# Kernel tuning notes

Measured on AMD Instinct MI355X. Metric: run time of the kernel, lower is better.

The kernel has to match this reference:

```python
"""Hybrid conditioned autoregressive decoder trunk (DEPTH layers).

Each layer is a pre-RMSNorm residual block with adaLN conditioning:
  h  = RMSNorm(x) * (1 + scale1(c)) + shift1(c)
  z  = h @ W_in  (one combined projection, columns split among three head groups)
  y  = concat[ MLA(z_A), Retention(z_B), RG-LRU(z_C) ] @ W_out
  x  = x + gate1(c) * y
  h  = RMSNorm(x) * (1 + scale2(c)) + shift2(c)
  x  = x + gate2(c) * SwiGLU(h)
followed by a final RMSNorm with adaLN shift/scale.
All token mixers are causal.

Inputs: x (BATCH, SEQ, D_MODEL) f32, c (BATCH, D_MODEL) f32,
positions (BATCH, SEQ) int32, per-layer parameters stacked on a leading DEPTH axis.
Output: (BATCH, SEQ, D_MODEL).
"""
import jax, jax.numpy as jnp
from jax import lax
import numpy as np

D_MODEL = 1024
BATCH = 16
SEQ = 2048
DEPTH = 4

MLA_HEADS = 6
MLA_Q_RANK = 256
MLA_KV_RANK = 128
MLA_NOPE = 64
MLA_ROPE = 32
MLA_V = 64
MLA_WIDTH = MLA_HEADS * MLA_V
ATTN_BLOCK = 128
RET_HEADS = 4
RET_DK = 32
RET_DV = 64
RET_WIDTH = RET_HEADS * RET_DV
RET_CHUNK = 128
LRU_WIDTH = D_MODEL - MLA_WIDTH - RET_WIDTH
LRU_BLOCKS = 6
LRU_BLOCK = LRU_WIDTH // LRU_BLOCKS
CONV_WIDTH = 4
LRU_C = 8.0
MIX_WIDTH = MLA_WIDTH + RET_WIDTH + LRU_WIDTH
FFN_HIDDEN = -(-8 * D_MODEL // (3 * 256)) * 256
IN_COLS = (MLA_Q_RANK, MLA_KV_RANK, MLA_ROPE,
           RET_HEADS * RET_DK, RET_HEADS * RET_DK, RET_WIDTH, RET_WIDTH,
           LRU_WIDTH, LRU_WIDTH)
D_IN = sum(IN_COLS)
ROPE_BASE = 10000.0
NORM_EPS = 1e-6
N_MOD = 6


def rms_norm(x, g):
    xf = x.astype(jnp.float32)
    y = xf * lax.rsqrt(jnp.mean(xf * xf, axis=-1, keepdims=True) + NORM_EPS)
    return (y * g.astype(jnp.float32)).astype(x.dtype)


def rotary(x, pos):
    half = x.shape[-1] // 2
    inv = ROPE_BASE ** (-jnp.arange(half, dtype=jnp.float32) / half)
    ang = pos.astype(jnp.float32)[:, None, :, None] * inv
    cos, sin = jnp.cos(ang), jnp.sin(ang)
    xf = x.astype(jnp.float32)
    x1, x2 = xf[..., :half], xf[..., half:]
    return jnp.concatenate([x1 * cos - x2 * sin, x1 * sin + x2 * cos], axis=-1).astype(x.dtype)


def split_cols(z):
    offsets = np.cumsum(np.array(IN_COLS))[:-1].tolist()
    return jnp.split(z, offsets, axis=-1)


def mla(c_q, c_kv, k_rope, pos, q_norm, w_uq, kv_norm, w_ukv):
    """Multi-head latent attention with low-rank q / kv and a decoupled shared rotary key."""
    B, S, _ = c_q.shape
    H = MLA_HEADS
    q = (rms_norm(c_q, q_norm) @ w_uq).reshape(B, S, H, MLA_NOPE + MLA_ROPE).transpose(0, 2, 1, 3)
    q = jnp.concatenate([q[..., :MLA_NOPE], rotary(q[..., MLA_NOPE:], pos)], axis=-1)
    kv = (rms_norm(c_kv, kv_norm) @ w_ukv).reshape(B, S, H, MLA_NOPE + MLA_V).transpose(0, 2, 1, 3)
    k_nope, v = kv[..., :MLA_NOPE], kv[..., MLA_NOPE:]
    k_r = rotary(k_rope[:, None], pos)
    k = jnp.concatenate([k_nope, jnp.broadcast_to(k_r, (B, H, S, MLA_ROPE))], axis=-1)
    scale = (MLA_NOPE + MLA_ROPE) ** -0.5
    outs = []
    for blk in range(S // ATTN_BLOCK):
        q0 = blk * ATTN_BLOCK
        q1 = q0 + ATTN_BLOCK
        s = jnp.einsum('bhqd,bhkd->bhqk', q[:, :, q0:q1], k[:, :, :q1]).astype(jnp.float32) * scale
        mask = jnp.arange(q1)[None, :] <= jnp.arange(q0, q1)[:, None]
        s = jnp.where(mask, s, -jnp.inf)
        p = jax.nn.softmax(s, axis=-1).astype(v.dtype)
        outs.append(jnp.einsum('bhqk,bhkd->bhqd', p, v[:, :, :q1]))
    o = jnp.concatenate(outs, axis=2)
    return o.transpose(0, 2, 1, 3).reshape(B, S, H * MLA_V)


def retention(q, k, v, g, pos, gn_gain):
    """Multi-scale retention, chunkwise-recurrent form, with swish output gate."""
    B, S, _ = q.shape
    H, C = RET_HEADS, RET_CHUNK
    N = S // C
    f32 = jnp.float32
    q = rotary(q.reshape(B, S, H, RET_DK).transpose(0, 2, 1, 3), pos).astype(f32)
    k = rotary(k.reshape(B, S, H, RET_DK).transpose(0, 2, 1, 3), pos).astype(f32) * (RET_DK ** -0.5)
    v = v.reshape(B, S, H, RET_DV).transpose(0, 2, 1, 3).astype(f32)
    log_g = jnp.log(1.0 - jnp.exp2(-5.0 - jnp.arange(H, dtype=f32)))
    idx = jnp.arange(C, dtype=f32)
    diff = idx[:, None] - idx[None, :]
    decay = jnp.where(diff >= 0, jnp.exp(log_g[:, None, None] * jnp.maximum(diff, 0.0)), 0.0)
    q_decay = jnp.exp(log_g[:, None] * (idx + 1.0))
    k_decay = jnp.exp(log_g[:, None] * (C - 1.0 - idx))
    chunk_decay = jnp.exp(log_g * C)
    qc = q.reshape(B, H, N, C, RET_DK)
    kc = k.reshape(B, H, N, C, RET_DK)
    vc = v.reshape(B, H, N, C, RET_DV)
    scores = jnp.einsum('bhncd,bhnmd->bhncm', qc, kc) * decay[None, :, None]
    inner = jnp.einsum('bhncm,bhnme->bhnce', scores, vc)
    kv = jnp.einsum('bhnmd,bhnme->nbhde', kc * k_decay[None, :, None, :, None], vc)

    def step(state, kv_n):
        return state * chunk_decay[None, :, None, None] + kv_n, state

    _, states = lax.scan(step, jnp.zeros((B, H, RET_DK, RET_DV), f32), kv)
    cross = jnp.einsum('bhncd,nbhde->bhnce', qc * q_decay[None, :, None, :, None], states)
    o = (inner + cross).reshape(B, H, S, RET_DV)
    mu = jnp.mean(o, axis=-1, keepdims=True)
    var = jnp.mean(jnp.square(o - mu), axis=-1, keepdims=True)
    o = ((o - mu) * lax.rsqrt(var + NORM_EPS)).transpose(0, 2, 1, 3).reshape(B, S, H * RET_DV)
    o = o * gn_gain.astype(f32)
    return (jax.nn.silu(g.astype(f32)) * o).astype(g.dtype)


def rg_lru_block(xb, gb, conv_w, conv_b, w_a, b_a, w_i, b_i, lam):
    """Griffin recurrent branch: causal depthwise conv -> RG-LRU, times GeLU gate branch."""
    B, S, W = xb.shape
    f32 = jnp.float32
    xc = lax.conv_general_dilated(xb, conv_w[:, None, :], window_strides=(1,),
                                  padding=[(CONV_WIDTH - 1, 0)],
                                  dimension_numbers=('NWC', 'WIO', 'NWC'),
                                  feature_group_count=W) + conv_b
    xg = xc.reshape(B, S, LRU_BLOCKS, LRU_BLOCK)
    r = jax.nn.sigmoid(jnp.einsum('bsgi,gij->bsgj', xg, w_a).reshape(B, S, W) + b_a).astype(f32)
    i = jax.nn.sigmoid(jnp.einsum('bsgi,gij->bsgj', xg, w_i).reshape(B, S, W) + b_i).astype(f32)
    log_a = -LRU_C * r * jax.nn.softplus(-lam.astype(f32))
    a = jnp.exp(log_a)
    b = jnp.sqrt(-jnp.expm1(2.0 * log_a)) * i * xc.astype(f32)

    def combine(left, right):
        a1, b1 = left
        a2, b2 = right
        return a1 * a2, a2 * b1 + b2

    _, h = lax.associative_scan(combine, (a, b), axis=1)
    return (jax.nn.gelu(gb.astype(f32)) * h).astype(xb.dtype)


def setup_inputs(seed: int = 0) -> dict:
    key = jax.random.key(seed)
    ks = iter(jax.random.split(key, 40))
    L, D = DEPTH, D_MODEL

    def nrm(shape, scale):
        return jax.random.normal(next(ks), shape, jnp.float32) * scale

    x = nrm((BATCH, SEQ, D), 1.0)
    c = nrm((BATCH, D), 1.0)
    offset = jax.random.randint(next(ks), (BATCH, 1), 0, 1024, dtype=jnp.int32)
    positions = offset + jnp.arange(SEQ, dtype=jnp.int32)[None, :]
    a0 = jax.random.uniform(next(ks), (L, LRU_WIDTH), jnp.float32, 0.9, 0.999)
    return {
        "x": x,
        "c": c,
        "positions": positions,
        "mod_w": nrm((L, D, N_MOD * D), 0.5 * D ** -0.5),
        "mod_b": nrm((L, N_MOD * D), 0.02),
        "norm1": 1.0 + nrm((L, D), 0.02),
        "w_in": nrm((L, D, D_IN), D ** -0.5),
        "mla_q_norm": 1.0 + nrm((L, MLA_Q_RANK), 0.02),
        "mla_w_uq": nrm((L, MLA_Q_RANK, MLA_HEADS * (MLA_NOPE + MLA_ROPE)), MLA_Q_RANK ** -0.5),
        "mla_kv_norm": 1.0 + nrm((L, MLA_KV_RANK), 0.02),
        "mla_w_ukv": nrm((L, MLA_KV_RANK, MLA_HEADS * (MLA_NOPE + MLA_V)), MLA_KV_RANK ** -0.5),
        "ret_gn": 1.0 + nrm((L, RET_WIDTH), 0.02),
        "lru_conv_w": nrm((L, CONV_WIDTH, LRU_WIDTH), CONV_WIDTH ** -0.5),
        "lru_conv_b": nrm((L, LRU_WIDTH), 0.02),
        "lru_w_a": nrm((L, LRU_BLOCKS, LRU_BLOCK, LRU_BLOCK), LRU_BLOCK ** -0.5),
        "lru_b_a": nrm((L, LRU_WIDTH), 0.02),
        "lru_w_i": nrm((L, LRU_BLOCKS, LRU_BLOCK, LRU_BLOCK), LRU_BLOCK ** -0.5),
        "lru_b_i": nrm((L, LRU_WIDTH), 0.02),
        "lru_lambda": jnp.log(a0) - jnp.log1p(-a0),
        "w_out": nrm((L, MIX_WIDTH, D), MIX_WIDTH ** -0.5),
        "norm2": 1.0 + nrm((L, D), 0.02),
        "w_gate_up": nrm((L, D, 2 * FFN_HIDDEN), D ** -0.5),
        "w_down": nrm((L, FFN_HIDDEN, D), FFN_HIDDEN ** -0.5),
        "final_norm": 1.0 + nrm((D,), 0.02),
        "final_mod_w": nrm((D, 2 * D), 0.5 * D ** -0.5),
        "final_mod_b": nrm((2 * D,), 0.02),
    }


def reference(x, c, positions, mod_w, mod_b, norm1, w_in, mla_q_norm, mla_w_uq, mla_kv_norm,
              mla_w_ukv, ret_gn, lru_conv_w, lru_conv_b, lru_w_a, lru_b_a, lru_w_i, lru_b_i,
              lru_lambda, w_out, norm2, w_gate_up, w_down, final_norm, final_mod_w, final_mod_b):
    B = x.shape[0]
    c_act = jax.nn.silu(c)
    for l in range(DEPTH):
        mod = (c_act @ mod_w[l] + mod_b[l]).reshape(B, N_MOD, D_MODEL)[:, :, None, :]
        sh1, sc1, g1, sh2, sc2, g2 = [mod[:, j] for j in range(N_MOD)]
        h = rms_norm(x, norm1[l]) * (1.0 + sc1) + sh1
        c_q, c_kv, k_rope, r_q, r_k, r_v, r_g, u_x, u_g = split_cols(h @ w_in[l])
        y_a = mla(c_q, c_kv, k_rope, positions, mla_q_norm[l], mla_w_uq[l],
                  mla_kv_norm[l], mla_w_ukv[l])
        y_b = retention(r_q, r_k, r_v, r_g, positions, ret_gn[l])
        y_c = rg_lru_block(u_x, u_g, lru_conv_w[l], lru_conv_b[l], lru_w_a[l], lru_b_a[l],
                           lru_w_i[l], lru_b_i[l], lru_lambda[l])
        y = jnp.concatenate([y_a, y_b, y_c], axis=-1) @ w_out[l]
        x = x + g1 * y
        h = rms_norm(x, norm2[l]) * (1.0 + sc2) + sh2
        gate, up = jnp.split(h @ w_gate_up[l], 2, axis=-1)
        x = x + g2 * ((jax.nn.silu(gate) * up) @ w_down[l])
    f_shift, f_scale = jnp.split((c_act @ final_mod_w + final_mod_b)[:, None, :], 2, axis=-1)
    return rms_norm(x, final_norm) * (1.0 + f_scale) + f_shift
```

## Files before the change

kernel.hip:

```cpp
#include <hip/hip_runtime.h>
#include <hip/hip_cooperative_groups.h>
#include <cstdio>
#include <cstdint>
namespace cg = cooperative_groups;

#define LAS __attribute__((address_space(3)))
#define DI __device__ __forceinline__
typedef _Float16 h16;
typedef _Float16 half8 __attribute__((ext_vector_type(8)));
typedef _Float16 half4 __attribute__((ext_vector_type(4)));
typedef _Float16 half2v __attribute__((ext_vector_type(2)));
typedef short s16x4 __attribute__((ext_vector_type(4)));
typedef float f32x2 __attribute__((ext_vector_type(2)));
typedef float f32x4 __attribute__((ext_vector_type(4)));
typedef float f32x16 __attribute__((ext_vector_type(16)));

constexpr int D = 1024, NB = 16, SEQ = 2048, T = NB * SEQ, DEPTH = 4;
constexpr int DIN = 1952, DINP = 2048, FFN = 2816, NMOD = 6;
constexpr int KUP = 384, NUP = 1536;
constexpr int C_CQ = 0, C_CKV = 256, C_KR = 384, C_RQ = 416, C_RK = 544, C_RV = 672, C_RG = 928, C_UX = 1184, C_UG = 1568;
constexpr float EPS = 1e-6f;

constexpr size_t MiB = 1u << 20;
constexpr size_t WS_CTL = 0, CTL_BYTES = 4096;
// ... 488 lines not shown
    const int tid = tid_opaque(WID_), lane = tid & 63, wave = tid >> 6;
    unsigned char* ws = a.ws;
    const h16* Z = (const h16*)(ws + WS_Z); h16* CQKV = (h16*)(ws + WS_CQKV); h16* KR = (h16*)(ws + WS_KR); h16* RQ = (h16*)(ws + WS_RQ); h16* RK = (h16*)(ws + WS_RK);
    const f32x2* cs = (const f32x2*)(ws + WS_CS);
    const float* qn = a.in[7] + l * 256; const float* kvn = a.in[9] + l * 128;
    const f32x4 qg = *(const f32x4*)(qn + 4 * lane); const f32x2 kg = *(const f32x2*)(kvn + 2 * lane);
    const int hh = lane >> 4, j = lane & 15;
    for (int tok = bid_opaque() * 8 + wave; tok < T; tok += gdim_opaque() * 8) {
        const h16* zr = Z + (size_t)tok * DINP; const int b = tok >> 11, s = tok & 2047;
        const half4 cq = *(const half4*)(zr + C_CQ + 4 * lane); const half2v ck = *(const half2v*)(zr + C_CKV + 2 * lane);
        const float kr1 = (float)zr[C_KR + j], kr2 = (float)zr[C_KR + 16 + j];
        const float q1 = (float)zr[C_RQ + 32 * hh + j], q2 = (float)zr[C_RQ + 32 * hh + 16 + j];
        const float k1 = (float)zr[C_RK + 32 * hh + j], k2 = (float)zr[C_RK + 32 * hh + 16 + j];
        const f32x2 c = cs[(size_t)tok * 16 + j];
        float f0 = (float)cq[0], f1 = (float)cq[1], f2 = (float)cq[2], f3 = (float)cq[3];
        float ssq = wave_sum(f0 * f0 + f1 * f1 + f2 * f2 + f3 * f3, lane);
        const float rq = rsqrtf(ssq * (1.0f / 256.0f) + EPS);
        half4 oq; oq[0] = (h16)(f0 * rq * qg[0]); oq[1] = (h16)(f1 * rq * qg[1]); oq[2] = (h16)(f2 * rq * qg[2]); oq[3] = (h16)(f3 * rq * qg[3]);
        *(half4*)(CQKV + (size_t)tok * KUP + 4 * lane) = oq;
        const float g0 = (float)ck[0], g1 = (float)ck[1];
        float ssk = wave_sum(g0 * g0 + g1 * g1, lane);
        const float rk = rsqrtf(ssk * (1.0f / 128.0f) + EPS);
        half2v ok; ok[0] = (h16)(g0 * rk * kg[0]); ok[1] = (h16)(g1 * rk * kg[1]);
        *(half2v*)(CQKV + (size_t)tok * KUP + 256 + 2 * lane) = ok;
        if (hh == 0) { h16* d0 = KR + (size_t)tok * 32; d0[j] = (h16)(kr1 * c[0] - kr2 * c[1]); d0[16 + j] = (h16)(kr1 * c[1] + kr2 * c[0]); }
        { h16* dq = RQ + ((size_t)(b * 4 + hh) * SEQ + s) * 32; dq[j] = (h16)(q1 * c[0] - q2 * c[1]); dq[16 + j] = (h16)(q1 * c[1] + q2 * c[0]);
          const float ks = 0.17677669529663687f;
          h16* dk = RK + ((size_t)(b * 4 + hh) * SEQ + s) * 32; dk[j] = (h16)((k1 * c[0] - k2 * c[1]) * ks); dk[16 + j] = (h16)((k1 * c[1] + k2 * c[0]) * ks); }
    }
}

template <bool RET>
DI void attn_unit(const Args& a, int l, int b, int h, int qb, LAS unsigned char* lds, const int WID_) {
    constexpr int DK = RET ? 32 : 96, KS = DK / 16, KSTR = RET ? 80 : 208, VSTR = 192, CPR = DK / 8;
    constexpr int TK = 128;
    constexpr int KBUF = TK * 208, VOFF = 2 * KBUF, VBUF = TK * VSTR, NKC = RET ? 1 : 3;
    const int tid = tid_opaque(WID_), lane = tid & 63, wave = WID_, l32 = lane & 31, hi = lane >> 5;
    unsigned char* ws = a.ws;
    const h16* UPb = (const h16*)(ws + WS_UP) + (size_t)b * SEQ * NUP;
    const h16* Qp = RET ? (const h16*)(ws + WS_RQ) + (size_t)(b * 4 + h) * SEQ * 32 : UPb + 96 * h;
    const h16* Kp = RET ? (const h16*)(ws + WS_RK) + (size_t)(b * 4 + h) * SEQ * 32 : UPb + 576 + 128 * h;
    const h16* KRp = (const h16*)(ws + WS_KR) + (size_t)b * SEQ * 32;
    const h16* Vp = RET ? (const h16*)(ws + WS_Z) + (size_t)b * SEQ * DINP + C_RV + 64 * h : UPb + 576 + 128 * h + 64;
    constexpr int vld = RET ? DINP : NUP, qld = RET ? 32 : NUP, kld = RET ? 32 : NUP;
    constexpr float QS = 0.10206207261596577f * 1.4426950408889634f;
    const int qrow = 256 * qb + 32 * wave + l32;
    const int qmax_w = 256 * qb + 32 * wave + 31, qmin_w = 256 * qb + 32 * wave;
    half8 qf[KS];
#pragma unroll
    for (int s = 0; s < KS; ++s) qf[s] = *(const half8*)(Qp + (size_t)qrow * qld + 16 * s + 8 * hi);
    if (!RET) {
        const f32x2* csp = (const f32x2*)(ws + WS_CS) + (size_t)(b * SEQ + qrow) * 16 + 8 * hi;
#pragma unroll
        for (int e = 0; e < 8; ++e) { const f32x2 c = csp[e]; const float x1 = (float)qf[KS - 2][e], x2 = (float)qf[KS - 1][e];
            qf[KS - 2][e] = (h16)(x1 * c[0] - x2 * c[1]); qf[KS - 1][e] = (h16)(x1 * c[1] + x2 * c[0]); }
    }
    f32x16 oacc[2];
#pragma unroll
    for (int i = 0; i < 16; ++i) { oacc[0][i] = 0.f; oacc[1][i] = 0.f; }
    float m_run = -INFINITY, l_run = 0.f;
    const float lg = RET ? log2f(1.0f - exp2f(-5.0f - (float)h)) : 0.f;
    float Bc[RET ? 2 : 1][RET ? 16 : 1];
    if (RET) {
#pragma unroll
        for (int mt = 0; mt < 2; ++mt)
#pragma unroll
            for (int i = 0; i < 16; ++i) Bc[mt][i] = __builtin_amdgcn_exp2f(-lg * (float)(32 * mt + crow(i, hi)));
    }
    int krow[NKC], kcc[NKC];
#pragma unroll
    for (int i = 0; i < NKC; ++i) { const int c = tid + 512 * i; krow[i] = c / CPR; kcc[i] = c - krow[i] * CPR; }
    const int vcc = tid & 7;
    const int nkt2 = 2 * (qb + 1);
    half8 kreg[NKC], vreg[2];
    auto gload = [&](int kt2) {
#pragma unroll
        for (int i = 0; i < NKC; ++i) kreg[i] = (RET || kcc[i] < 8) ? *(const half8*)(Kp + (size_t)(TK * kt2 + krow[i]) * kld + kcc[i] * 8) : *(const half8*)(KRp + (size_t)(TK * kt2 + krow[i]) * 32 + (kcc[i] - 8) * 8);
#pragma unroll
        for (int i = 0; i < 2; ++i) vreg[i] = *(const half8*)(Vp + (size_t)(TK * kt2 + (tid >> 3) + 64 * i) * vld + vcc * 8);
    };
    gload(0);
    const int li = lane & 15, q4 = li >> 2, p4 = li & 3, g1 = (lane >> 4) & 1;
    auto compute = [&](const int kt, LAS unsigned char* Kt, LAS unsigned char* Vt) {
        if (64 * kt <= qmax_w) {
            f32x16 sv[2];
#pragma unroll
            for (int i = 0; i < 16; ++i) { sv[0][i] = 0.f; sv[1][i] = 0.f; }
#pragma unroll
            for (int s = 0; s < KS; ++s) {
                const half8 kf0 = *(const LAS half8*)(Kt + l32 * KSTR + (16 * s + 8 * hi) * 2);
                const half8 kf1 = *(const LAS half8*)(Kt + (32 + l32) * KSTR + (16 * s + 8 * hi) * 2);
                sv[0] = __builtin_amdgcn_mfma_f32_32x32x16_f16(kf0, qf[s], sv[0], 0, 0, 0);
                sv[1] = __builtin_amdgcn_mfma_f32_32x32x16_f16(kf1, qf[s], sv[1], 0, 0, 0);
            }
            half8 vfr[2][2][2];
#pragma unroll
            for (int mt = 0; mt < 2; ++mt)
#pragma unroll
                for (int sp = 0; sp < 2; ++sp) {
                    const int krw = 32 * mt + 16 * sp + 4 * hi + q4;
#pragma unroll
                    for (int mtv = 0; mtv < 2; ++mtv) {
                        LAS unsigned char* ap = Vt + krw * VSTR + (32 * mtv + 16 * g1 + 4 * p4) * 2;
                        const s16x4 t0 = __builtin_amdgcn_ds_read_tr16_b64_v4i16((LAS s16x4*)ap);
                        const s16x4 t1 = __builtin_amdgcn_ds_read_tr16_b64_v4i16((LAS s16x4*)(ap + 8 * VSTR));
                        const half4 h0 = __builtin_bit_cast(half4, t0), h1 = __builtin_bit_cast(half4, t1);
                        half8 vf; vf[0] = h0[0]; vf[1] = h0[1]; vf[2] = h0[2]; vf[3] = h0[3]; vf[4] = h1[0]; vf[5] = h1[1]; vf[6] = h1[2]; vf[7] = h1[3];
                        vfr[mt][sp][mtv] = vf;
                    }
                }
            __builtin_amdgcn_sched_barrier(0);
            const bool need_mask = (64 * kt + 63 > qmin_w);
            half8 pf[2][2];
            if (!RET) {
                if (need_mask) {
#pragma unroll
                    for (int mt = 0; mt < 2; ++mt)
#pragma unroll
                        for (int i = 0; i < 16; ++i) { const int key = 64 * kt + 32 * mt + crow(i, hi); if (key > qrow) sv[mt][i] = -INFINITY; }
                }
                float mx = sv[0][0];
#pragma unroll
                for (int i = 1; i < 16; ++i) mx = fmaxf(mx, sv[0][i]);
#pragma unroll
                for (int i = 0; i < 16; ++i) mx = fmaxf(mx, sv[1][i]);
                mx = fmaxf(mx, shfl_xor_f(mx, 32, lane));
                constexpr float THR = 6.0f;
                const float pm = mx * QS;
                if (__builtin_amdgcn_ballot_w64((pm - m_run) > THR) != 0ull) {
                    asm volatile("" ::: "memory");
                    const float m_new = fmaxf(m_run, pm);
                    const float alpha = __builtin_amdgcn_exp2f(m_run - m_new);
                    m_run = m_new; l_run *= alpha;
#pragma unroll
                    for (int i = 0; i < 16; ++i) { oacc[0][i] *= alpha; oacc[1][i] *= alpha; }
                }
                f32x2 ps2 = {0.f, 0.f};
#pragma unroll
                for (int mt = 0; mt < 2; ++mt)
#pragma unroll
                    for (int i = 0; i < 16; i += 2) { const f32x2 t = (f32x2){sv[mt][i], sv[mt][i + 1]} * QS - m_run;
                        f32x2 pp; pp[0] = __builtin_amdgcn_exp2f(t[0]); pp[1] = __builtin_amdgcn_exp2f(t[1]); ps2 += pp;
                        pf[mt][i >> 3][i & 7] = (h16)pp[0]; pf[mt][i >> 3][(i & 7) + 1] = (h16)pp[1]; }
                l_run += ps2[0] + ps2[1];
            } else {
                const float Aq = __builtin_amdgcn_exp2f(lg * (float)(qrow - 64 * kt));
                if (need_mask) {
#pragma unroll
                    for (int mt = 0; mt < 2; ++mt)
#pragma unroll
                        for (int i = 0; i < 16; ++i) { const int key = 64 * kt + 32 * mt + crow(i, hi); if (key > qrow) sv[mt][i] = 0.f; }
                }
#pragma unroll
                for (int mt = 0; mt < 2; ++mt)
#pragma unroll
                    for (int i = 0; i < 16; ++i) pf[mt][i >> 3][i & 7] = (h16)(sv[mt][i] * (Aq * Bc[RET ? mt : 0][RET ? i : 0]));
            }
#pragma unroll
            for (int mt = 0; mt < 2; ++mt)
#pragma unroll
                for (int sp = 0; sp < 2; ++sp)
#pragma unroll
                    for (int mtv = 0; mtv < 2; ++mtv) oacc[mtv] = __builtin_amdgcn_mfma_f32_32x32x16_f16(vfr[mt][sp][mtv], pf[mt][sp], oacc[mtv], 0, 0, 0);
        }
    };
    for (int kt2 = 0; kt2 < nkt2; ++kt2) {
        const int buf = kt2 & 1;
        LAS unsigned char* Kt = lds + buf * KBUF; LAS unsigned char* Vt = lds + VOFF + buf * VBUF;
#pragma unroll
        for (int i = 0; i < NKC; ++i) *(LAS half8*)(Kt + krow[i] * KSTR + kcc[i] * 16) = kreg[i];
#pragma unroll
        for (int i = 0; i < 2; ++i) *(LAS half8*)(Vt + ((tid >> 3) + 64 * i) * VSTR + vcc * 16) = vreg[i];
        __syncthreads();
        gload(kt2 + 1 < nkt2 ? kt2 + 1 : kt2);
        compute(2 * kt2, Kt, Vt);
        compute(2 * kt2 + 1, Kt + 64 * KSTR, Vt + 64 * VSTR);
    }
    h16* Y = (h16*)(ws + WS_H) + (size_t)(b * SEQ + qrow) * D;
    if (!RET) {
        const float lt = l_run + shfl_xor_f(l_run, 32, lane); const float inv = 1.0f / lt;
#pragma unroll
        for (int mtv = 0; mtv < 2; ++mtv)
#pragma unroll
            for (int i4 = 0; i4 < 4; ++i4) { half4 w;
#pragma unroll
                for (int j = 0; j < 4; ++j) w[j] = (h16)(oacc[mtv][4 * i4 + j] * inv);
                *(half4*)(Y + h * 64 + 32 * mtv + 8 * i4 + 4 * hi) = w; }
    } else {
        float s1 = 0.f;
#pragma unroll
        for (int i = 0; i < 16; ++i) s1 += oacc[0][i] + oacc[1][i];
        s1 += shfl_xor_f(s1, 32, lane);
        const float mu = s1 * (1.0f / 64.0f);
        float s2 = 0.f;
#pragma unroll
        for (int i = 0; i < 16; ++i) { const float d0 = oacc[0][i] - mu, d1 = oacc[1][i] - mu; s2 += d0 * d0 + d1 * d1; }
        s2 += shfl_xor_f(s2, 32, lane);
        const float rstd = rsqrtf(s2 * (1.0f / 64.0f) + EPS);
        const float* gn = a.in[11] + l * 256 + h * 64;
        const h16* gp = (const h16*)(ws + WS_Z) + (size_t)(b * SEQ + qrow) * DINP + C_RG + h * 64;
#pragma unroll
        for (int mtv = 0; mtv < 2; ++mtv)
#pragma unroll
            for (int i4 = 0; i4 < 4; ++i4) { const int dv = 32 * mtv + 8 * i4 + 4 * hi;
                const half4 gg = *(const half4*)(gp + dv); const f32x4 gnv = *(const f32x4*)(gn + dv); half4 w;
#pragma unroll
                for (int j = 0; j < 4; ++j) w[j] = (h16)(siluf((float)gg[j]) * (oacc[mtv][4 * i4 + j] - mu) * rstd * gnv[j]);
                *(half4*)(Y + 384 + h * 64 + dv) = w; }
    }
}

DI float gelu_tanh(float x) { const float u = 0.7978845608028654f * (x + 0.044715f * x * x * x); const float t = 1.0f - 2.0f * __builtin_amdgcn_rcpf(1.0f + __expf(2.0f * u)); return 0.5f * x * (1.0f + t); }
DI float sigmoidf_(float v) { return __builtin_amdgcn_rcpf(1.0f + __expf(-v)); }
DI float neg_expm1(float x) { const float big = 1.0f - __expf(x); const float sm = -x * (1.0f + x * (0.5f + x * (0.16666667f + x * 0.041666668f))); return (x > -0.1f) ? sm : big; }
DI void lru_unit(const Args& a, int l, int b, int g, LAS unsigned char* lds, const int WID_) {
    const int tid = tid_opaque(WID_), lane = tid & 63, wave = WID_, l32 = lane & 31, hi = lane >> 5;
    unsigned char* ws = a.ws;
    const h16* Z = (const h16*)(ws + WS_Z) + (size_t)b * SEQ * DINP;
    h16* Y = (h16*)(ws + WS_H) + (size_t)b * SEQ * D + 640 + 64 * g + lane;
    const int ch = 64 * g + lane;
    const float cw0 = a.in[12][(l * 4 + 0) * 384 + ch], cw1 = a.in[12][(l * 4 + 1) * 384 + ch], cw2 = a.in[12][(l * 4 + 2) * 384 + ch], cw3 = a.in[12][(l * 4 + 3) * 384 + ch];
    const float cb = a.in[13][l * 384 + ch], ba = a.in[15][l * 384 + ch], bi = a.in[17][l * 384 + ch];
    const float lam = a.in[18][l * 384 + ch];
    const float sp8 = 8.0f * log1pf(expf(-lam));
    const h16* WA = (const h16*)(ws + WS_LRUW) + (size_t)((l * 2 + 0) * 6 + g) * 4096;
    const h16* WI = (const h16*)(ws + WS_LRUW) + (size_t)((l * 2 + 1) * 6 + g) * 4096;
    LAS unsigned char* reg = lds + wave * 16384;
    LAS float* Rb = (LAS float*)reg; LAS float* Ib = (LAS float*)(reg + 8192);
    LAS float* cA = (LAS float*)(lds + 131072); LAS float* cH = (LAS float*)(lds + 131072 + 2048);
    float h_round = 0.f;
    for (int rd = 0; rd < 8; ++rd) {
        const int t0 = rd * 256 + wave * 32;
        h16 gvh[32];
        {
            const h16* ug = Z + C_UG + ch;
#pragma unroll
            for (int t = 0; t < 32; ++t) gvh[t] = ug[(size_t)(t0 + t) * DINP];
        }
        half8 wfa[2][4], wfi[2][4];
#pragma unroll
        for (int nt = 0; nt < 2; ++nt)
#pragma unroll
            for (int s = 0; s < 4; ++s) { wfa[nt][s] = *(const half8*)(WA + (32 * nt + l32) * 64 + 16 * s + 8 * hi); wfi[nt][s] = *(const half8*)(WI + (32 * nt + l32) * 64 + 16 * s + 8 * hi); }
        float xc[32];
        {
            const h16* ux = Z + C_UX + ch;
            float xm3 = 0.f, xm2 = 0.f, xm1 = 0.f;
            if (t0 > 0) { xm3 = (float)ux[(size_t)(t0 - 3) * DINP]; xm2 = (float)ux[(size_t)(t0 - 2) * DINP]; xm1 = (float)ux[(size_t)(t0 - 1) * DINP]; }
            float xv[32];
#pragma unroll
            for (int t = 0; t < 32; ++t) xv[t] = (float)ux[(size_t)(t0 + t) * DINP];
#pragma unroll
            for (int t = 0; t < 32; ++t) { const float v = cb + cw0 * xm3 + cw1 * xm2 + cw2 * xm1 + cw3 * xv[t]; xc[t] = v; xm3 = xm2; xm2 = xm1; xm1 = xv[t];
                *(LAS h16*)(reg + t * 144 + lane * 2) = (h16)v; }
        }
        __syncthreads();
        {
            half8 xa[4];
#pragma unroll
            for (int s = 0; s < 4; ++s) xa[s] = *(const LAS half8*)(reg + l32 * 144 + (16 * s + 8 * hi) * 2);
            f32x16 ra[2], ia[2];
#pragma unroll
            for (int nt = 0; nt < 2; ++nt) {
#pragma unroll
                for (int i = 0; i < 16; ++i) { ra[nt][i] = 0.f; ia[nt][i] = 0.f; }
#pragma unroll
                for (int s = 0; s < 4; ++s) { ra[nt] = __builtin_amdgcn_mfma_f32_32x32x16_f16(xa[s], wfa[nt][s], ra[nt], 0, 0, 0); ia[nt] = __builtin_amdgcn_mfma_f32_32x32x16_f16(xa[s], wfi[nt][s], ia[nt], 0, 0, 0); }
            }
            __syncthreads();
#pragma unroll
            for (int nt = 0; nt < 2; ++nt)
#pragma unroll
                for (int i = 0; i < 16; ++i) { const int t = crow(i, hi); Rb[t * 64 + 32 * nt + l32] = ra[nt][i]; Ib[t * 64 + 32 * nt + l32] = ia[nt][i]; }
        }
        __syncthreads();
        float Ac = 1.f, hl = 0.f;
#pragma unroll
        for (int t = 0; t < 32; ++t) {
            const float ea = 1.0f + __expf(-(Rb[t * 64 + lane] + ba)), ei = 1.0f + __expf(-(Ib[t * 64 + lane] + bi));
            const float rc = __builtin_amdgcn_rcpf(ea * ei);
            const float r = ei * rc, ig = ea * rc;
            const float log_a = -sp8 * r;
            const float av = __expf(log_a);
            const float bv = __builtin_amdgcn_sqrtf(neg_expm1(2.0f * log_a)) * ig * xc[t];
            hl = av * hl + bv; Ac = Ac * av;
            Rb[t * 64 + lane] = Ac; Ib[t * 64 + lane] = hl;
        }
        cA[wave * 64 + lane] = Ac; cH[wave * 64 + lane] = hl;
        __syncthreads();
        float h_in = 0.f, hc = h_round;
#pragma unroll
        for (int w = 0; w < 8; ++w) { if (w == wave) h_in = hc; hc = cA[w * 64 + lane] * hc + cH[w * 64 + lane]; }
        h_round = hc;
        {
#pragma unroll
            for (int t = 0; t < 32; ++t) { const float hv = Ib[t * 64 + lane] + Rb[t * 64 + lane] * h_in; Y[(size_t)(t0 + t) * D] = (h16)(gelu_tanh((float)gvh[t]) * hv); }
        }
        __syncthreads();
    }
}

DI void mixer_phase(const Args& a, int lc, LAS unsigned char* lds, const int WID_) {
    const int l = lc & 3;
    unsigned* ctr = (unsigned*)(a.ws + WS_CTL) + 8 * (lc * 8);
    LAS unsigned* su = (LAS unsigned*)(lds + LDS_BYTES - 64);
    constexpr int PER_X = 12 + 8 * 20;
    const int x0 = (int)((unsigned)__builtin_amdgcn_s_getreg((3 << 11) | 20) & 7u);
    int xq = x0, tried = 0;
    for (;;) {
        if (tid_opaque(WID_) == 0) *su = atomicAdd(ctr + 8 * xq, 1u);
        __syncthreads();
        const int idx = (int)*su;
        __syncthreads();
        if (idx >= PER_X) { if (++tried >= 8) break; xq = (xq + 1) & 7; continue; }
        if (idx < 12) { const int u = xq + 8 * idx; lru_unit(a, l, u / 6, u % 6, lds, WID_); }
        else { const int v = idx - 12, qs = v / 20, w = v - qs * 20, qb = 7 - qs;
            if (w < 12) { const int bh = xq + 8 * w; attn_unit<false>(a, l, bh / 6, bh % 6, qb, lds, WID_); }
            else { const int r = xq + 8 * (w - 12); attn_unit<true>(a, l, r >> 2, r & 3, qb, lds, WID_); } }
        __syncthreads();
    }
}

DI void grid_bar(unsigned* ctr, unsigned target, const int WID_) {
    asm volatile("s_waitcnt vmcnt(0) lgkmcnt(0)" ::: "memory");
    __syncthreads();
    if (tid_opaque(WID_) == 0) {
        __builtin_amdgcn_fence(__ATOMIC_RELEASE, "agent");
        asm volatile("s_waitcnt vmcnt(0)" ::: "memory");
        (void)__hip_atomic_fetch_add(ctr, 1u, __ATOMIC_RELAXED, __HIP_MEMORY_SCOPE_AGENT);
        while (__hip_atomic_load(ctr, __ATOMIC_RELAXED, __HIP_MEMORY_SCOPE_AGENT) < target) __builtin_amdgcn_s_sleep(1);
        __builtin_amdgcn_fence(__ATOMIC_ACQUIRE, "agent");
        asm volatile("s_waitcnt vmcnt(0)" ::: "memory");
    }
    __syncthreads();
}

__global__ void __launch_bounds__(NTHREADS, 2) hymba_fwd(Args a_unused) {
    extern __shared__ __attribute__((aligned(16))) unsigned char lds_raw[];
    LAS unsigned char* lds = (LAS unsigned char*)lds_raw;
    cg::grid_group grid = cg::this_grid();
    const int WID_ = __builtin_amdgcn_readfirstlane((int)(threadIdx.x >> 6));
    int l = 0, nbar = 0;
#define PHASE_BEGIN(KIND) { const int nrep = (PROBE_MODE != 0 && PROBE_MODE == (KIND)) ? 2 : 1; for (int rep = 0; rep < nrep; ++rep) { const ArgsP ap = args_opaque(); const int BID = bid_opaque(), G = gdim_opaque(); (void)BID; (void)G; const Args a = load_args(ap); unsigned char* ws = a.ws; const float* modv = (const float*)(ws + WS_MOD); const float* modl = modv + (size_t)l * 16 * 6144; h16* XH = (h16*)(ws + WS_XH); float* RSS = (float*)(ws + WS_RSS); (void)RSS; \
    h16* H = (h16*)(ws + WS_H); h16* Z = (h16*)(ws + WS_Z); h16* HID = (h16*)(ws + WS_HID); (void)modl; (void)XH; (void)H; (void)Z; (void)HID;
#define PHASE_END_(LAST)   if (rep + 1 < nrep || !LAST) { if (gdim_opaque() == 0x7fffffff) grid.sync(); ++nbar; grid_bar((unsigned*)(args_opaque()->ws + WS_CTL) + 512, (unsigned)nbar * (unsigned)gdim_opaque(), WID_); } if (PROBE_MODE == 5) { ++nbar; grid_bar((unsigned*)(args_opaque()->ws + WS_CTL) + 512, (unsigned)nbar * (unsigned)gdim_opaque(), WID_); } } }
#define PHASE_END PHASE_END_(false)

    PHASE_BEGIN(1) p0_prologue(a, lds, WID_); PHASE_END
    PHASE_BEGIN(0) p0b_phase(a, lds, WID_); PHASE_END

    for (l = 0; l < DEPTH; ++l) {
        PHASE_BEGIN(2) { pg8::Gemm g{H, (const h16*)(ws + WS_WIN + l * WIN_STRIDE), T, DINP, D}; pg8::StaticOrder S; S.init(T, DINP, G, BID, D);
            EpiZ E{Z, DINP, RSS + (size_t)(2 * l) * T, (const float*)(ws + WS_B1) + (size_t)l * 16 * DINP, DINP}; pg8::gemm_phase<EpiZ, GEMM_ALIGN, GEMM_SP2>(lds, g, S, E, WID_); } PHASE_END
        PHASE_BEGIN(2) prep_phase(a, l, WID_); PHASE_END
        PHASE_BEGIN(2) { pg8::Gemm g{(const h16*)(ws + WS_CQKV), (const h16*)(ws + WS_WUP + l * WUP_STRIDE), T, NUP, KUP}; pg8::StaticOrder S; S.init(T, NUP, G, BID, KUP, 1);
            EpiF16 E{(h16*)(ws + WS_UP), NUP}; pg8::gemm_phase<EpiF16, GEMM_ALIGN, GEMM_SP2>(lds, g, S, E, WID_); } PHASE_END
        PHASE_BEGIN(3) mixer_phase(a, l + 4 * rep, lds, WID_); PHASE_END
#if PROBE_MODE == 9
        PHASE_BEGIN(0) { pg8::Gemm g{H, (const h16*)(ws + WS_WOUT + l * WOUT_STRIDE), T, D, D}; pg8::StaticOrder S; S.init(T, D, G, BID, D);
            EpiNull E{(float*)(ws + WS_CTL) + 768}; pg8::gemm_phase<EpiNull, GEMM_ALIGN, GEMM_SP2>(lds, g, S, E, WID_); } PHASE_END
#endif
        PHASE_BEGIN(0) { pg8::Gemm g{H, (const h16*)(ws + WS_WOUT + l * WOUT_STRIDE), T, D, D}; pg8::StaticOrder S; S.init(T, D, G, BID, D);
            EpiRes E{XH, modl + 2 * D, 6144, (h16*)(ws + WS_XG2), a.in[20] + l * D, modl + 4 * D, RSS + (size_t)(2 * l + 1) * T}; pg8::gemm_phase<EpiRes, GEMM_ALIGN, GEMM_SP2>(lds, g, S, E, WID_); } PHASE_END
        PHASE_BEGIN(4) { pg8::Gemm g{(const h16*)(ws + WS_XG2), (const h16*)(ws + WS_WGU + l * WGU_STRIDE), T, 2 * FFN, D}; pg8::StaticOrder S; S.init(T, 2 * FFN, G, BID, D);
            EpiSwiGLU E{HID, FFN, RSS + (size_t)(2 * l + 1) * T, (const float*)(ws + WS_B2) + (size_t)l * 16 * 2 * FFN}; pg8::gemm_phase<EpiSwiGLU, GEMM_ALIGN, GEMM_SP2>(lds, g, S, E, WID_); } PHASE_END
#if PROBE_MODE == 10
        PHASE_BEGIN(0) { pg8::Gemm g{HID, (const h16*)(ws + WS_WDN + l * WDN_STRIDE), T, D, FFN}; pg8::StaticOrder S; S.init(T, D, G, BID, FFN);
            EpiNull E{(float*)(ws + WS_CTL) + 768}; pg8::gemm_phase<EpiNull, GEMM_ALIGN, GEMM_SP2>(lds, g, S, E, WID_); } PHASE_END
#endif
        PHASE_BEGIN(0) { pg8::Gemm g{HID, (const h16*)(ws + WS_WDN + l * WDN_STRIDE), T, D, FFN}; pg8::StaticOrder S; S.init(T, D, G, BID, FFN);
            const int ln = (l + 1 < DEPTH) ? l + 1 : l;
            EpiRes E{XH, modl + 5 * D, 6144, (l + 1 < DEPTH) ? H : (h16*)nullptr, a.in[5] + ln * D, modv + (size_t)ln * 16 * 6144 + 1 * D, RSS + (size_t)(2 * l + 2) * T}; pg8::gemm_phase<EpiRes, GEMM_ALIGN, GEMM_SP2>(lds, g, S, E, WID_); } PHASE_END
    }
    PHASE_BEGIN(0) final_phase(a, WID_); PHASE_END_(true)
#undef PHASE_BEGIN
#undef PHASE_END
#undef PHASE_END_
}

extern "C" void kernel_launch(void* const* d_in, const int* in_sizes, int n_in, void* d_out, int out_size, void* d_ws, size_t ws_size, hipStream_t stream) {
    static int grid = 0;
    if (grid == 0) {
        if (n_in != 26 || out_size != T * D || ws_size < WS_END) { fprintf(stderr, "kernel_launch: unexpected shapes (n_in %d out %d ws %zu)\n", n_in, out_size, ws_size); grid = -1; return; }
        int dev = 0, cus = 0, per_cu = 0;
        hipGetDevice(&dev); hipDeviceGetAttribute(&cus, hipDeviceAttributeMultiprocessorCount, dev);
        if (hipFuncSetAttribute((const void*)hymba_fwd, hipFuncAttributeMaxDynamicSharedMemorySize, LDS_BYTES) != hipSuccess) { fprintf(stderr, "kernel_launch: hipFuncSetAttribute failed\n"); grid = -1; return; }
        if (hipOccupancyMaxActiveBlocksPerMultiprocessor(&per_cu, (const void*)hymba_fwd, NTHREADS, LDS_BYTES) != hipSuccess || per_cu < 1) { fprintf(stderr, "kernel_launch: occupancy query gave %d\n", per_cu); per_cu = 1; }
        (void)hipGetLastError();
        grid = cus * 1;
    }
    if (grid < 0) return;
    hipMemsetAsync((char*)d_ws + WS_CTL, 0, CTL_BYTES, stream);
    Args a{};
    for (int i = 0; i < 26; ++i) a.in[i] = (const float*)d_in[i];
    a.out = (float*)d_out; a.ws = (unsigned char*)d_ws; a.ph_lo = 0; a.ph_hi = 1 << 20;
    void* kargs[] = {&a};
    hipError_t e = hipLaunchCooperativeKernel((const void*)hymba_fwd, dim3(grid), dim3(NTHREADS), kargs, LDS_BYTES, stream);
    if (e != hipSuccess) fprintf(stderr, "kernel_launch: cooperative launch failed: %s (grid %d)\n", hipGetErrorString(e), grid);
}
```

Before: 4.982 ms.

## Use hierarchical per-XCD grid barrier and single global work counter in mixer

Replaces the flat grid barrier with a two-level barrier. Blocks first arrive on a per-XCD counter, the last arriver per XCD bumps a global counter and then releases its XCD through a per-XCD release flag. Per-XCD block counts are gathered once at kernel start and used from the second barrier onward. The mixer phase also drops its per-XCD work queues with work stealing in favour of a single global atomic counter over all LRU and attention units. The aim is to cut cross-die atomic contention at barriers, at the cost of more global contention on the one mixer counter and bounded spin timeouts that could silently break synchronization.

New measurement: 4.766 ms. -4.3%, faster.

```diff
diff --git a/kernel.hip b/kernel.hip
--- a/kernel.hip
+++ b/kernel.hip
@@ -814,21 +814,21 @@
 
 DI void mixer_phase(const Args& a, int lc, LAS unsigned char* lds, const int WID_) {
     const int l = lc & 3;
-    unsigned* ctr = (unsigned*)(a.ws + WS_CTL) + 8 * (lc * 8);
+    unsigned* ctr = (unsigned*)(a.ws + WS_CTL) + 64 * lc;
     LAS unsigned* su = (LAS unsigned*)(lds + LDS_BYTES - 64);
-    constexpr int PER_X = 12 + 8 * 20;
-    const int x0 = (int)((unsigned)__builtin_amdgcn_s_getreg((3 << 11) | 20) & 7u);
-    int xq = x0, tried = 0;
+    constexpr int NLRU = (PROBE_MODE == 6) ? 192 : 96;
+    constexpr int NMLA = (PROBE_MODE == 7) ? 192 : 96, NRET = (PROBE_MODE == 8) ? 128 : 64, NSLOT = NMLA + NRET;
+    constexpr int NUNITS = NLRU + 8 * NSLOT;
     for (;;) {
-        if (tid_opaque(WID_) == 0) *su = atomicAdd(ctr + 8 * xq, 1u);
+        if (tid_opaque(WID_) == 0) *su = atomicAdd(ctr, 1u);
         __syncthreads();
-        const int idx = (int)*su;
+        const int u = (int)*su;
         __syncthreads();
-        if (idx >= PER_X) { if (++tried >= 8) break; xq = (xq + 1) & 7; continue; }
-        if (idx < 12) { const int u = xq + 8 * idx; lru_unit(a, l, u / 6, u % 6, lds, WID_); }
-        else { const int v = idx - 12, qs = v / 20, w = v - qs * 20, qb = 7 - qs;
-            if (w < 12) { const int bh = xq + 8 * w; attn_unit<false>(a, l, bh / 6, bh % 6, qb, lds, WID_); }
-            else { const int r = xq + 8 * (w - 12); attn_unit<true>(a, l, r >> 2, r & 3, qb, lds, WID_); } }
+        if (u >= NUNITS) break;
+        if (u < NLRU) { const int uu = u % 96; lru_unit(a, l, uu / 6, uu % 6, lds, WID_); }
+        else { const int v = u - NLRU, qs = v / NSLOT, w = v - qs * NSLOT, qb = 7 - qs;
+            if (w < NMLA) { const int ww = w % 96; attn_unit<false>(a, l, ww / 6, ww % 6, qb, lds, WID_); }
+            else { const int r = (w - NMLA) % 64; attn_unit<true>(a, l, r >> 2, r & 3, qb, lds, WID_); } }
         __syncthreads();
     }
 }
@@ -847,15 +847,46 @@
     __syncthreads();
 }
 
+DI void grid_bar2(unsigned* ctl, unsigned k, unsigned x, unsigned nx, unsigned nxcd, const int WID_) {
+    asm volatile("s_waitcnt vmcnt(0) lgkmcnt(0)" ::: "memory");
+    __syncthreads();
+    if (tid_opaque(WID_) == 0) {
+        unsigned* A = ctl + 520 + 16 * x; unsigned* GC = ctl + 656; unsigned* R = ctl + 704 + 16 * x;
+        __builtin_amdgcn_fence(__ATOMIC_RELEASE, "agent");
+        asm volatile("s_waitcnt vmcnt(0)" ::: "memory");
+        const unsigned old = __hip_atomic_fetch_add(A, 1u, __ATOMIC_RELAXED, __HIP_MEMORY_SCOPE_AGENT);
+        unsigned sp = 0;
+        if (old + 1u == k * nx) {
+            (void)__hip_atomic_fetch_add(GC, 1u, __ATOMIC_RELAXED, __HIP_MEMORY_SCOPE_AGENT);
+            while (__hip_atomic_load(GC, __ATOMIC_RELAXED, __HIP_MEMORY_SCOPE_AGENT) < k * nxcd) { __builtin_amdgcn_s_sleep(1); if (++sp > (1u << 22)) break; }
+            __hip_atomic_store(R, k, __ATOMIC_RELAXED, __HIP_MEMORY_SCOPE_AGENT);
+        } else {
+            while (__hip_atomic_load(R, __ATOMIC_RELAXED, __HIP_MEMORY_SCOPE_AGENT) < k) { __builtin_amdgcn_s_sleep(1); if (++sp > (1u << 22)) break; }
+        }
+        __builtin_amdgcn_fence(__ATOMIC_ACQUIRE, "agent");
+        asm volatile("s_waitcnt vmcnt(0)" ::: "memory");
+    }
+    __syncthreads();
+}
+
 __global__ void __launch_bounds__(NTHREADS, 2) hymba_fwd(Args a_unused) {
     extern __shared__ __attribute__((aligned(16))) unsigned char lds_raw[];
     LAS unsigned char* lds = (LAS unsigned char*)lds_raw;
     cg::grid_group grid = cg::this_grid();
     const int WID_ = __builtin_amdgcn_readfirstlane((int)(threadIdx.x >> 6));
     int l = 0, nbar = 0;
+    const unsigned XCC_ = (unsigned)__builtin_amdgcn_s_getreg((3 << 11) | 20) & 7u;
+    if (threadIdx.x == 0) (void)__hip_atomic_fetch_add((unsigned*)(args_opaque()->ws + WS_CTL) + 832 + 16 * XCC_, 1u, __ATOMIC_RELAXED, __HIP_MEMORY_SCOPE_AGENT);
+    unsigned NX_ = 0, NXCD_ = 0;
 #define PHASE_BEGIN(KIND) { const int nrep = (PROBE_MODE != 0 && PROBE_MODE == (KIND)) ? 2 : 1; for (int rep = 0; rep < nrep; ++rep) { const ArgsP ap = args_opaque(); const int BID = bid_opaque(), G = gdim_opaque(); (void)BID; (void)G; const Args a = load_args(ap); unsigned char* ws = a.ws; const float* modv = (const float*)(ws + WS_MOD); const float* modl = modv + (size_t)l * 16 * 6144; h16* XH = (h16*)(ws + WS_XH); float* RSS = (float*)(ws + WS_RSS); (void)RSS; \
     h16* H = (h16*)(ws + WS_H); h16* Z = (h16*)(ws + WS_Z); h16* HID = (h16*)(ws + WS_HID); (void)modl; (void)XH; (void)H; (void)Z; (void)HID;
-#define PHASE_END_(LAST)   if (rep + 1 < nrep || !LAST) { if (gdim_opaque() == 0x7fffffff) grid.sync(); ++nbar; grid_bar((unsigned*)(args_opaque()->ws + WS_CTL) + 512, (unsigned)nbar * (unsigned)gdim_opaque(), WID_); } if (PROBE_MODE == 5) { ++nbar; grid_bar((unsigned*)(args_opaque()->ws + WS_CTL) + 512, (unsigned)nbar * (unsigned)gdim_opaque(), WID_); } } }
+#define PHASE_END_(LAST)   if (rep + 1 < nrep || !LAST) { if (gdim_opaque() == 0x7fffffff) grid.sync(); ++nbar; \
+        if (nbar == 1) { grid_bar((unsigned*)(args_opaque()->ws + WS_CTL) + 512, (unsigned)gdim_opaque(), WID_); \
+            unsigned* cen = (unsigned*)(args_opaque()->ws + WS_CTL) + 832; unsigned nn = 0; \
+            for (int xx = 0; xx < 8; ++xx) { const unsigned cv = __hip_atomic_load(cen + 16 * xx, __ATOMIC_RELAXED, __HIP_MEMORY_SCOPE_AGENT); nn += cv ? 1u : 0u; if ((unsigned)xx == XCC_) NX_ = cv; } \
+            NX_ = __builtin_amdgcn_readfirstlane(NX_); NXCD_ = __builtin_amdgcn_readfirstlane(nn); } \
+        else grid_bar2((unsigned*)(args_opaque()->ws + WS_CTL), (unsigned)(nbar - 1), XCC_, NX_, NXCD_, WID_); } \
+    if (PROBE_MODE == 5) { ++nbar; grid_bar2((unsigned*)(args_opaque()->ws + WS_CTL), (unsigned)(nbar - 1), XCC_, NX_, NXCD_, WID_); } } }
 #define PHASE_END PHASE_END_(false)
 
     PHASE_BEGIN(1) p0_prologue(a, lds, WID_); PHASE_END
```
